# Optimization experiments

Hardware: AMD Instinct MI355X
Metric: run time of the kernel (lower is better)

## Reference

```python
"""Two-layer hybrid decoder trunk: parallel gated token mixers + dense SwiGLU.

Each layer:
  h = RMSNorm(x)
  one combined input projection h @ w_in -> [q | k | v | u,v (SGU) | branch gate logits]
  branch A: causal sliding-window GQA (window 128) with QK-norm, rotary (theta 1e4)
            and learned per-head attention sinks, computed over banded 128-blocks
  branch B: chunked causal spatial gating unit (gMLP): u * (tril(W_s) v_norm + b),
            chunks of 128 positions, one 128x128 W_s per channel group
  each branch is projected to D_MODEL, merged by per-channel sigmoid gates
  (one gate per branch, computed from h), then one output projection; residual add.
  h2 = RMSNorm(x); x += SwiGLU(h2); residual add.
Input x: (BATCH, SEQ, D_MODEL) float32.  Output: (BATCH, SEQ, D_MODEL).
"""
import jax, jax.numpy as jnp
from jax import lax

D_MODEL = 2048
BATCH = 4
SEQ = 2048
DEPTH = 2

HEAD_DIM = 64
N_Q_HEADS = 16
N_KV_HEADS = 4
Q_PER_KV = N_Q_HEADS // N_KV_HEADS
ATTN_WIDTH = N_Q_HEADS * HEAD_DIM
KV_WIDTH = N_KV_HEADS * HEAD_DIM
WINDOW = 128
BLOCK = 128
ROPE_THETA = 10000.0
SGU_GROUPS = 8
SGU_GROUP_DIM = 128
SGU_WIDTH = SGU_GROUPS * SGU_GROUP_DIM
CHUNK = 128
N_BRANCHES = 2
D_FF = ((-(-8 * D_MODEL // 3) + 255) // 256) * 256
IN_WIDTH = ATTN_WIDTH + 2 * KV_WIDTH + 2 * SGU_WIDTH + N_BRANCHES * D_MODEL
EPS = 1e-6


def rms_norm(x, g):
    xf = x.astype(jnp.float32)
    y = xf * lax.rsqrt(jnp.mean(xf * xf, axis=-1, keepdims=True) + EPS)
    return (y * g.astype(jnp.float32)).astype(x.dtype)


def rope_tables(seq):
    pos = jnp.arange(seq, dtype=jnp.float32)
    inv_freq = jnp.power(ROPE_THETA, -jnp.arange(0, HEAD_DIM, 2, dtype=jnp.float32) / HEAD_DIM)
    ang = pos[:, None] * inv_freq[None, :]
    return jnp.cos(ang), jnp.sin(ang)


def apply_rope(x, cos, sin):
    xf = x.astype(jnp.float32)
    half = HEAD_DIM // 2
    x1, x2 = xf[..., :half], xf[..., half:]
    c, s = cos[None, :, None, :], sin[None, :, None, :]
    return jnp.concatenate([x1 * c - x2 * s, x2 * c + x1 * s], axis=-1).astype(x.dtype)


def sliding_window_attention(q, k, v, sinks):
    B, S = q.shape[0], q.shape[1]
    nb = S // BLOCK
    qb = q.reshape(B, nb, BLOCK, N_KV_HEADS, Q_PER_KV, HEAD_DIM)
    kb = k.reshape(B, nb, BLOCK, N_KV_HEADS, HEAD_DIM)
    vb = v.reshape(B, nb, BLOCK, N_KV_HEADS, HEAD_DIM)

    def with_prev(t):
        prev = jnp.pad(t[:, :-1], ((0, 0), (1, 0), (0, 0), (0, 0), (0, 0)))
        return jnp.concatenate([prev, t], axis=2)

    kw, vw = with_prev(kb), with_prev(vb)
    scale = HEAD_DIM ** -0.5
    scores = jnp.einsum('bnqhgd,bnkhd->bnhgqk', qb, kw).astype(jnp.float32) * scale
    q_pos = jnp.arange(BLOCK)[:, None] + BLOCK
    k_pos = jnp.arange(2 * BLOCK)[None, :]
    diff = q_pos - k_pos
    band = (diff >= 0) & (diff < WINDOW)
    valid = (jnp.arange(nb)[:, None, None] > 0) | (k_pos >= BLOCK)[None]
    mask = (band[None] & valid)[None, :, None, None]
    scores = jnp.where(mask, scores, -1e30)
    sink = jnp.broadcast_to(
        sinks.astype(jnp.float32).reshape(N_KV_HEADS, Q_PER_KV)[None, None, :, :, None, None],
        scores.shape[:-1] + (1,))
    probs = jax.nn.softmax(jnp.concatenate([scores, sink], axis=-1), axis=-1)[..., :-1]
    out = jnp.einsum('bnhgqk,bnkhd->bnqhgd', probs.astype(v.dtype), vw)
    return out.reshape(B, S, ATTN_WIDTH)


def chunked_sgu(uv, w_s, b_s, ln_g, ln_b):
    B, S = uv.shape[0], uv.shape[1]
    nc = S // CHUNK
    u, v = uv[..., :SGU_WIDTH], uv[..., SGU_WIDTH:]
    vf = v.astype(jnp.float32).reshape(B, S, SGU_GROUPS, SGU_GROUP_DIM)
    mu = jnp.mean(vf, axis=-1, keepdims=True)
    var = jnp.mean(jnp.square(vf - mu), axis=-1, keepdims=True)
    vn = ((vf - mu) * lax.rsqrt(var + EPS) * ln_g.reshape(SGU_GROUPS, SGU_GROUP_DIM)
          + ln_b.reshape(SGU_GROUPS, SGU_GROUP_DIM)).astype(v.dtype)
    vc = vn.reshape(B, nc, CHUNK, SGU_GROUPS, SGU_GROUP_DIM)
    tri = jnp.tril(jnp.ones((CHUNK, CHUNK), dtype=bool))
    w = jnp.where(tri[None], w_s, jnp.zeros_like(w_s))
    s = jnp.einsum('gij,bnjgd->bnigd', w, vc) + jnp.transpose(b_s)[None, None, :, :, None]
    return u * s.reshape(B, S, SGU_WIDTH)


def setup_inputs(seed: int = 0) -> dict:
    key = jax.random.key(seed)
    ks = jax.random.split(key, 17)
    D = D_MODEL

    def nrm(k, shape, scale):
        return jax.random.normal(k, shape, jnp.float32) * scale

    return {
        "x": nrm(ks[0], (BATCH, SEQ, D), 1.0),
        "mix_norm": 1.0 + nrm(ks[1], (DEPTH, D), 0.02),
        "w_in": nrm(ks[2], (DEPTH, D, IN_WIDTH), D ** -0.5),
        "q_norm": 1.0 + nrm(ks[3], (DEPTH, HEAD_DIM), 0.02),
        "k_norm": 1.0 + nrm(ks[4], (DEPTH, HEAD_DIM), 0.02),
        "sinks": nrm(ks[5], (DEPTH, N_Q_HEADS), 0.5),
        "sgu_ln_g": 1.0 + nrm(ks[6], (DEPTH, SGU_WIDTH), 0.02),
        "sgu_ln_b": nrm(ks[7], (DEPTH, SGU_WIDTH), 0.02),
        "w_spatial": nrm(ks[8], (DEPTH, SGU_GROUPS, CHUNK, CHUNK), 0.5 * CHUNK ** -0.5),
        "b_spatial": 1.0 + nrm(ks[9], (DEPTH, SGU_GROUPS, CHUNK), 0.02),
        "w_attn_branch": nrm(ks[10], (DEPTH, ATTN_WIDTH, D), ATTN_WIDTH ** -0.5),
        "w_sgu_branch": nrm(ks[11], (DEPTH, SGU_WIDTH, D), SGU_WIDTH ** -0.5),
        "w_out": nrm(ks[12], (DEPTH, D, D), D ** -0.5),
        "ffn_norm": 1.0 + nrm(ks[13], (DEPTH, D), 0.02),
        "w_gate": nrm(ks[14], (DEPTH, D, D_FF), D ** -0.5),
        "w_up": nrm(ks[15], (DEPTH, D, D_FF), D ** -0.5),
        "w_down": nrm(ks[16], (DEPTH, D_FF, D), D_FF ** -0.5),
    }


def reference(x, mix_norm, w_in, q_norm, k_norm, sinks, sgu_ln_g, sgu_ln_b, w_spatial,
              b_spatial, w_attn_branch, w_sgu_branch, w_out, ffn_norm, w_gate, w_up, w_down):
    B, S = x.shape[0], x.shape[1]
    cos, sin = rope_tables(S)
    cuts = [ATTN_WIDTH, ATTN_WIDTH + KV_WIDTH, ATTN_WIDTH + 2 * KV_WIDTH,
            ATTN_WIDTH + 2 * KV_WIDTH + 2 * SGU_WIDTH]
    for l in range(DEPTH):
        h = rms_norm(x, mix_norm[l])
        proj = h @ w_in[l]
        q, k, v, uv, gate_logits = jnp.split(proj, cuts, axis=-1)
        q = apply_rope(rms_norm(q.reshape(B, S, N_Q_HEADS, HEAD_DIM), q_norm[l]), cos, sin)
        k = apply_rope(rms_norm(k.reshape(B, S, N_KV_HEADS, HEAD_DIM), k_norm[l]), cos, sin)
        v = v.reshape(B, S, N_KV_HEADS, HEAD_DIM)
        branch_a = sliding_window_attention(q, k, v, sinks[l]) @ w_attn_branch[l]
        branch_b = chunked_sgu(jax.nn.gelu(uv), w_spatial[l], b_spatial[l],
                               sgu_ln_g[l], sgu_ln_b[l]) @ w_sgu_branch[l]
        gates = jax.nn.sigmoid(gate_logits)
        merged = gates[..., :D_MODEL] * branch_a + gates[..., D_MODEL:] * branch_b
        x = x + merged @ w_out[l]
        h2 = rms_norm(x, ffn_norm[l])
        x = x + (jax.nn.silu(h2 @ w_gate[l]) * (h2 @ w_up[l])) @ w_down[l]
    return x
```

## Files before the change

### kernel.hip

```cpp
#include <hip/hip_runtime.h>
#include <hip/hip_cooperative_groups.h>
#include <cstdio>
#include <cstdint>
namespace cg = cooperative_groups;

#ifndef MK_ONE_LAUNCH
#define MK_ONE_LAUNCH 1
#endif

namespace pg8 {
#define PG8_LAS __attribute__((address_space(3)))
typedef unsigned short bf16_t;
typedef short bf16x8 __attribute__((ext_vector_type(8)));
typedef float f32x4 __attribute__((ext_vector_type(4)));
typedef unsigned u32x4 __attribute__((ext_vector_type(4)));
typedef unsigned u32x2 __attribute__((ext_vector_type(2)));
constexpr int BM = 256, BK = 64, HALF = 128, HTB = HALF * BK * 2  , STAGE_BYTES = 8 * HTB, NXCD = 8, WGM = 4;

__host__ __device__ __forceinline__ int lds_byte(int r, int c) { const int st = (r >> 4) * 2 + (c >> 5), rr = r & 15, cc = c & 31, ob = rr * 64 + cc * 2; return st * 1024 + (ob ^ (((ob >> 9) & 1) << 5)); }
__host__ __device__ __forceinline__ void stage_rc(int b, int& R, int& C) { const int st = b / 1024, sb = b % 1024, swz = sb ^ (((sb >> 9) & 1) << 5); R = (st >> 1) * 16 + swz / 64; C = (st & 1) * 32 + (swz % 64) / 2; }
__host__ __device__ __forceinline__ int perm32(int rho) { const int n = rho >> 4, i = rho & 15; return 8 * (i >> 2) + 4 * n + (i & 3); }

struct Unit { int pm, pn, part; };
struct Gemm { const bf16_t* A; const bf16_t* Bt; const bf16_t* A1; const bf16_t* Bt1; int M, N, K; };

struct StaticOrder {
    int nM, nN, nwg, G, c, dual;
    __host__ __device__ void init(int M, int N, int G_, int c_, int dual_) { nM = M / BM; nN = N / BM; nwg = nM * nN; G = G_; c = c_; dual = dual_; }
    __host__ __device__ bool next(int i, Unit& u) const {
        const int ii = dual ? (i >> 1) : i; u.part = dual ? (i & 1) : 0;
        const long L = (long)ii * G + c; if (L >= nwg) return false;
        int wgid = (int)L; { const int q = nwg / NXCD, r = nwg % NXCD, xcd = wgid % NXCD, off = wgid / NXCD; wgid = (xcd < r ? xcd * (q + 1) : r * (q + 1) + (xcd - r) * q) + off; }
        const int nig = WGM * nN, gid = wgid / nig, fm = gid * WGM, gsz = (nM - fm) < WGM ? (nM - fm) : WGM;
        u.pm = fm + ((wgid % nig) % gsz); u.pn = (wgid % nig) / gsz; return true;
    }
    __device__ __forceinline__ void a_ready(const Unit&) const {}
    __device__ __forceinline__ void done(const Unit&) const {}
};

__device__ __forceinline__ unsigned cvt_pk_bf16(float lo, float hi) { unsigned r; asm volatile("v_cvt_pk_bf16_f32 %0, %1, %2" : "=v"(r) : "v"(lo), "v"(hi)); return r; }
__device__ __forceinline__ void st16_wt(void* p, u32x4 v) { asm volatile("global_store_dwordx4 %0, %1, off sc1\n\ts_nop 1" :: "v"(p), "v"(v) : "memory"); }
__device__ __forceinline__ float bf_lo(unsigned w) { return __uint_as_float(w << 16); }
__device__ __forceinline__ float bf_hi(unsigned w) { return __uint_as_float(w & 0xffff0000u); }
__device__ __forceinline__ float sigmoid_f(float v) { return __builtin_amdgcn_rcpf(1.0f + __expf(-v)); }
__device__ __forceinline__ float gelu_f(float x) { const float y2 = 1.5957691216057308f * x * (1.0f + 0.044715f * x * x); return x * sigmoid_f(y2); }

constexpr int D_MODEL = 2048, IN_W = 7680, D_FF = 5632, MROWS = 8192, SEQ = 2048;
constexpr int C_K = 1024, C_V = 1280, C_U = 1536, C_VS = 2560, C_GA = 3584, C_GB = 5632;
constexpr float EPS = 1e-6f;

struct EpiProj {
    static constexpr bool PERM = true, AFTER_DRAIN = false, CHAIN = false;
    bf16_t* O; const float* ssq; const PG8_LAS float* rs; int pm0;
    __device__ __forceinline__ void operator()(const f32x4 (&acc)[2][2][4][2], const Unit& u, int wr, int wc, int fr, int fq) const {
        const int row0 = u.pm * BM + wr * 64 + fr, col0 = u.pn * BM + wc * 32 + 8 * fq; const bool sig = u.pn >= 14;
        float rr[2][4];
        if (u.pm == pm0) {
#pragma unroll
            for (int ai = 0; ai < 2; ++ai)
#pragma unroll
                for (int m = 0; m < 4; ++m) rr[ai][m] = rs[ai * HALF + wr * 64 + m * 16 + fr];
        } else {
#pragma unroll
            for (int ai = 0; ai < 2; ++ai)
#pragma unroll
                for (int m = 0; m < 4; ++m) { const float* p = ssq + (size_t)(2 * fq) * MROWS + row0 + ai * HALF + m * 16; rr[ai][m] = p[0] + p[MROWS]; }
#pragma unroll
            for (int ai = 0; ai < 2; ++ai)
#pragma unroll
                for (int m = 0; m < 4; ++m) { float t = rr[ai][m]; t += __shfl_xor(t, 16); t += __shfl_xor(t, 32); rr[ai][m] = rsqrtf(t * (1.0f / D_MODEL) + EPS); }
        }
#pragma unroll
        for (int ai = 0; ai < 2; ++ai)
#pragma unroll
            for (int m = 0; m < 4; ++m) { const int row = row0 + ai * HALF + m * 16; const float r = rr[ai][m]; bf16_t* rowp = O + (size_t)row * IN_W + col0;
#pragma unroll
                for (int bj = 0; bj < 2; ++bj) { f32x4 v0 = acc[ai][bj][m][0] * r, v1 = acc[ai][bj][m][1] * r;
                    if (sig) {
#pragma unroll
                        for (int j = 0; j < 4; ++j) { v0[j] = sigmoid_f(v0[j]); v1[j] = sigmoid_f(v1[j]); } }
                    u32x4 w; w.x = cvt_pk_bf16(v0[0], v0[1]); w.y = cvt_pk_bf16(v0[2], v0[3]); w.z = cvt_pk_bf16(v1[0], v1[1]); w.w = cvt_pk_bf16(v1[2], v1[3]);
                    if (sig) st16_wt(rowp + bj * HALF, w); else *(u32x4*)(rowp + bj * HALF) = w; } }
    }
};
struct EpiMerge {
    static constexpr bool PERM = true, AFTER_DRAIN = false, CHAIN = true;
    const bf16_t* P; bf16_t* O;
    __device__ __forceinline__ void operator()(f32x4 (&acc)[2][2][4][2], const Unit& u, int wr, int wc, int fr, int fq) const {
        const int row0 = u.pm * BM + wr * 64 + fr, col0 = u.pn * BM + wc * 32 + 8 * fq;
#pragma unroll
        for (int ai = 0; ai < 2; ++ai)
#pragma unroll
            for (int mp = 0; mp < 2; ++mp) {
                u32x4 ga[2][2], gb[2][2];
#pragma unroll
                for (int mm = 0; mm < 2; ++mm)
#pragma unroll
                    for (int bj = 0; bj < 2; ++bj) { const bf16_t* gp = P + (size_t)(row0 + ai * HALF + (2 * mp + mm) * 16) * IN_W + col0 + bj * HALF;
                        gb[mm][bj] = *(const u32x4*)(gp + C_GB); ga[mm][bj] = *(const u32x4*)(gp + (u.part ? C_GB : C_GA)); }
#pragma unroll
                for (int mm = 0; mm < 2; ++mm)
#pragma unroll
                    for (int bj = 0; bj < 2; ++bj) { const int m = 2 * mp + mm, row = row0 + ai * HALF + m * 16, col = col0 + bj * HALF; const u32x4 a = ga[mm][bj], b = gb[mm][bj];
                        f32x4 a0, a1, b0, b1; a0[0] = bf_lo(a.x); a0[1] = bf_hi(a.x); a0[2] = bf_lo(a.y); a0[3] = bf_hi(a.y); a1[0] = bf_lo(a.z); a1[1] = bf_hi(a.z); a1[2] = bf_lo(a.w); a1[3] = bf_hi(a.w);
                        b0[0] = bf_lo(b.x); b0[1] = bf_hi(b.x); b0[2] = bf_lo(b.y); b0[3] = bf_hi(b.y); b1[0] = bf_lo(b.z); b1[1] = bf_hi(b.z); b1[2] = bf_lo(b.w); b1[3] = bf_hi(b.w);
#pragma unroll
                        for (int j = 0; j < 4; ++j) { b0[j] = fmaxf(b0[j], 1e-30f); b1[j] = fmaxf(b1[j], 1e-30f); }
                        if (u.part == 0) {
#pragma unroll
                            for (int j = 0; j < 4; ++j) { acc[ai][bj][m][0][j] *= a0[j] * __builtin_amdgcn_rcpf(b0[j]); acc[ai][bj][m][1][j] *= a1[j] * __builtin_amdgcn_rcpf(b1[j]); }
                        } else { const f32x4 v0 = acc[ai][bj][m][0] * b0, v1 = acc[ai][bj][m][1] * b1;
                            u32x4 w; w.x = cvt_pk_bf16(v0[0], v0[1]); w.y = cvt_pk_bf16(v0[2], v0[3]); w.z = cvt_pk_bf16(v1[0], v1[1]); w.w = cvt_pk_bf16(v1[2], v1[3]);
                            *(u32x4*)(O + (size_t)row * D_MODEL + col) = w; } } }
    }
};
struct EpiRes {
    static constexpr bool PERM = true, AFTER_DRAIN = false, CHAIN = false;
    float* Xout; bf16_t* XB; float* ssq_out; int aux; PG8_LAS float* red;
    __device__ __forceinline__ void operator()(const f32x4 (&acc)[2][2][4][2], const Unit& u, int wr, int wc, int fr, int fq) const {
        const int row0 = u.pm * BM + wr * 64 + fr, col0 = u.pn * BM + wc * 32 + 8 * fq;
#pragma unroll
        for (int ai = 0; ai < 2; ++ai) {
            u32x4 xw[4][2];
#pragma unroll
            for (int m = 0; m < 4; ++m)
#pragma unroll
                for (int bj = 0; bj < 2; ++bj) xw[m][bj] = *(const u32x4*)(XB + (size_t)(row0 + ai * HALF + m * 16) * D_MODEL + col0 + bj * HALF);
#pragma unroll
            for (int m = 0; m < 4; ++m) { const int row = row0 + ai * HALF + m * 16; float ss = 0.f;
#pragma unroll
                for (int bj = 0; bj < 2; ++bj) { const size_t o = (size_t)row * D_MODEL + col0 + bj * HALF; const u32x4 t = xw[m][bj];
                    f32x4 v0, v1; v0[0] = bf_lo(t.x); v0[1] = bf_hi(t.x); v0[2] = bf_lo(t.y); v0[3] = bf_hi(t.y); v1[0] = bf_lo(t.z); v1[1] = bf_hi(t.z); v1[2] = bf_lo(t.w); v1[3] = bf_hi(t.w);
                    v0 = v0 + acc[ai][bj][m][0]; v1 = v1 + acc[ai][bj][m][1];
                    if (aux) { u32x4 w; w.x = cvt_pk_bf16(v0[0], v0[1]); w.y = cvt_pk_bf16(v0[2], v0[3]); w.z = cvt_pk_bf16(v1[0], v1[1]); w.w = cvt_pk_bf16(v1[2], v1[3]);
                        *(u32x4*)(XB + o) = w;
                        ss += (v0[0] * v0[0] + v0[1] * v0[1]) + (v0[2] * v0[2] + v0[3] * v0[3]) + (v1[0] * v1[0] + v1[1] * v1[1]) + (v1[2] * v1[2] + v1[3] * v1[3]); }
                    else { *(f32x4*)(Xout + o) = v0; *(f32x4*)(Xout + o + 4) = v1; } }
                if (aux) { ss += __shfl_xor(ss, 16); ss += __shfl_xor(ss, 32); if (fq == 0) red[(ai * HALF + wr * 64 + m * 16 + fr) * 4 + wc] = ss; } } }
        if (aux) {
            asm volatile("s_waitcnt lgkmcnt(0)" ::: "memory"); __builtin_amdgcn_s_barrier(); asm volatile("" ::: "memory");
            const int t = (wr * 4 + wc) * 64 + fq * 16 + fr;
            if (t < BM) { const f32x4 p = *(const PG8_LAS f32x4*)(red + 4 * t); ssq_out[(size_t)u.pn * MROWS + u.pm * BM + t] = (p[0] + p[1]) + (p[2] + p[3]); }
        }
    }
};
struct EpiSwiglu {
    static constexpr bool PERM = true, AFTER_DRAIN = false, CHAIN = false;
    bf16_t* O; const float* ssq; const PG8_LAS float* rs; int pm0;
    __device__ __forceinline__ void operator()(const f32x4 (&acc)[2][2][4][2], const Unit& u, int wr, int wc, int fr, int fq) const {
        const int row0 = u.pm * BM + wr * 64 + fr, col0 = u.pn * HALF + wc * 32 + 8 * fq;
        float rr[2][4];
        if (u.pm == pm0) {
#pragma unroll
            for (int ai = 0; ai < 2; ++ai)
#pragma unroll
                for (int m = 0; m < 4; ++m) rr[ai][m] = rs[ai * HALF + wr * 64 + m * 16 + fr];
        } else {
#pragma unroll
            for (int ai = 0; ai < 2; ++ai)
#pragma unroll
                for (int m = 0; m < 4; ++m) { const float* p = ssq + (size_t)(2 * fq) * MROWS + row0 + ai * HALF + m * 16; rr[ai][m] = p[0] + p[MROWS]; }
#pragma unroll
            for (int ai = 0; ai < 2; ++ai)
#pragma unroll
                for (int m = 0; m < 4; ++m) { float t = rr[ai][m]; t += __shfl_xor(t, 16); t += __shfl_xor(t, 32); rr[ai][m] = rsqrtf(t * (1.0f / D_MODEL) + EPS); }
        }
#pragma unroll
        for (int ai = 0; ai < 2; ++ai)
#pragma unroll
            for (int m = 0; m < 4; ++m) { const int row = row0 + ai * HALF + m * 16; const float r = rr[ai][m];
                float o[8];
#pragma unroll
                for (int n = 0; n < 2; ++n)
#pragma unroll
                    for (int j = 0; j < 4; ++j) { const float g = acc[ai][0][m][n][j] * r, up = acc[ai][1][m][n][j] * r; o[4 * n + j] = g * sigmoid_f(g) * up; }
                u32x4 w; w.x = cvt_pk_bf16(o[0], o[1]); w.y = cvt_pk_bf16(o[2], o[3]); w.z = cvt_pk_bf16(o[4], o[5]); w.w = cvt_pk_bf16(o[6], o[7]);
                *(u32x4*)(O + (size_t)row * D_FF + col0) = w; }
    }
};

template <class Epi, class Sched, bool ALIGN_EPI = false, bool SP2 = false>
__device__ __forceinline__ void gemm_phase(PG8_LAS unsigned char* lds, const Gemm g, const Sched& S, const Epi& E) {
    int tid_ = threadIdx.x; asm volatile("" : "+v"(tid_));
    const int tid = tid_, wid = __builtin_amdgcn_readfirstlane(tid >> 6), lane = tid & 63, wr = wid >> 2, wc = wid & 3, fr = lane & 15, fq = lane >> 4;
    const int K = g.K, nt = K / BK;
    unsigned voffA[2], voffB[2];
#pragma unroll
    for (int i = 0; i < 2; ++i) { int R, C; stage_rc(tid * 16 + i * 8192, R, C); const int Rb = Epi::PERM ? ((R & ~31) + perm32(R & 31)) : R;
        voffA[i] = (unsigned)(R * K + C) * 2u; voffB[i] = (unsigned)(Rb * K + C) * 2u; }
    const size_t kstep = (size_t)(BK * 2);
    const size_t hstep = (size_t)HALF * K * 2;
    const size_t tstep = 2 * hstep;
    const unsigned ldsw = (unsigned)wid * 1024u;
    const int aoff = lds_byte(wr * 64 + fr, fq * 8), boff = lds_byte(wc * 32 + fr, fq * 8);
#define PG8_SA(b, h) (((b) * 2 + (h)) * HTB)
#define PG8_SB(b, h) ((4 + (b) * 2 + (h)) * HTB)
#define PG8_STAGE(bufoff, gbase, voff) do { _Pragma("unroll") for (int _i = 0; _i < 2; ++_i) \
        __builtin_amdgcn_global_load_lds((const unsigned*)((const char*)(gbase) + (voff)[_i]), (PG8_LAS unsigned*)(lds + (bufoff) + ldsw + _i * 8192), 16, 0, 0); } while (0)
#define PG8_LDA(dst, b, h) do { _Pragma("unroll") for (int m = 0; m < 4; ++m) _Pragma("unroll") for (int k = 0; k < 2; ++k) dst[m][k] = *(const PG8_LAS bf16x8*)(lds + PG8_SA(b, h) + aoff + m * 2048 + k * 1024); } while (0)
#define PG8_LDB(dst, b, h) do { _Pragma("unroll") for (int n = 0; n < 2; ++n) _Pragma("unroll") for (int k = 0; k < 2; ++k) dst[n][k] = *(const PG8_LAS bf16x8*)(lds + PG8_SB(b, h) + boff + n * 2048 + k * 1024); } while (0)
#define PG8_MMA(ai, bj, At, Bt) do { __builtin_amdgcn_s_setprio(1); _Pragma("unroll") for (int m = 0; m < 4; ++m) _Pragma("unroll") for (int n = 0; n < 2; ++n) _Pragma("unroll") for (int k = 0; k < 2; ++k) \
        acc[ai][bj][m][n] = __builtin_amdgcn_mfma_f32_16x16x32_bf16(Bt[n][k], At[m][k], acc[ai][bj][m][n], 0, 0, 0); __builtin_amdgcn_s_setprio(0); } while (0)
#define PG8_WAIT_V(n) asm volatile("s_waitcnt vmcnt(" #n ")" ::: "memory")
#define PG8_WAIT_L(n) asm volatile("s_waitcnt lgkmcnt(" #n ")" ::: "memory")
#define PG8_BAR __builtin_amdgcn_s_barrier()
#define PG8_SCHED __builtin_amdgcn_sched_barrier(0)
    Unit cur, nxt; int ui = 0;
    if (!S.next(0, cur)) return;
    f32x4 acc[2][2][4][2];
#pragma unroll
    for (int a = 0; a < 2; ++a)
#pragma unroll
        for (int b = 0; b < 2; ++b)
#pragma unroll
            for (int m = 0; m < 4; ++m)
#pragma unroll
                for (int n = 0; n < 2; ++n) acc[a][b][m][n] = (f32x4){0.f, 0.f, 0.f, 0.f};
    bf16x8 At[4][2], B0[2][2], B1[2][2];
    const char* cA = (const char*)(cur.part ? g.A1 : g.A) + (size_t)cur.pm * tstep; const char* cB = (const char*)(cur.part ? g.Bt1 : g.Bt) + (size_t)cur.pn * tstep;
    S.a_ready(cur);
    if constexpr (SP2) {
        PG8_STAGE(PG8_SB(0, 0), cB, voffB); PG8_STAGE(PG8_SB(0, 1), cB + hstep, voffB); PG8_STAGE(PG8_SA(0, 0), cA, voffA); PG8_STAGE(PG8_SA(0, 1), cA + hstep, voffA);
        if (wr == 1) PG8_BAR;
        PG8_WAIT_V(2); PG8_BAR;
        PG8_STAGE(PG8_SB(1, 0), cB + kstep, voffB); PG8_STAGE(PG8_SA(1, 0), cA + kstep, voffA); PG8_STAGE(PG8_SB(1, 1), cB + hstep + kstep, voffB);
        PG8_WAIT_V(6); PG8_BAR;
    } else {
        PG8_STAGE(PG8_SB(0, 0), cB, voffB); PG8_STAGE(PG8_SA(0, 0), cA, voffA); PG8_STAGE(PG8_SB(0, 1), cB + hstep, voffB); PG8_STAGE(PG8_SA(0, 1), cA + hstep, voffA);
        if (wr == 1) PG8_BAR;
        PG8_WAIT_V(4); PG8_BAR;
        PG8_STAGE(PG8_SB(1, 0), cB + kstep, voffB); PG8_STAGE(PG8_SA(1, 0), cA + kstep, voffA); PG8_STAGE(PG8_SB(1, 1), cB + hstep + kstep, voffB);
        PG8_WAIT_V(6); PG8_BAR;
    }
    for (;;) {
        const bool has_next = S.next(ui + 1, nxt);
        const char* nA = has_next ? (const char*)(nxt.part ? g.A1 : g.A) + (size_t)nxt.pm * tstep : cA; const char* nB = has_next ? (const char*)(nxt.part ? g.Bt1 : g.Bt) + (size_t)nxt.pn * tstep : cB;
        for (int t = 0; t < nt; t += 2) {
            const bool last = (t == nt - 2);
            const char* a1 = cA + (size_t)(t + 1) * kstep;
            const char* a2 = last ? nA : cA + (size_t)(t + 2) * kstep; const char* b2 = last ? nB : cB + (size_t)(t + 2) * kstep;
            const char* a3 = a2 + kstep; const char* b3 = b2 + kstep;
            if (last && has_next) S.a_ready(nxt);
            if constexpr (SP2) {
            PG8_LDB(B0, 0, 0); PG8_LDB(B1, 0, 1); PG8_SCHED; PG8_LDA(At, 0, 0); PG8_STAGE(PG8_SA(1, 1), a1 + hstep, voffA);
            PG8_WAIT_V(8); PG8_WAIT_L(0); PG8_BAR; PG8_MMA(0, 0, At, B0); PG8_MMA(0, 1, At, B1); PG8_BAR; PG8_SCHED;
            PG8_LDA(At, 0, 1); PG8_STAGE(PG8_SB(0, 0), b2, voffB); PG8_STAGE(PG8_SB(0, 1), b2 + hstep, voffB); PG8_STAGE(PG8_SA(0, 0), a2, voffA);
            PG8_WAIT_V(8); PG8_WAIT_L(0); PG8_BAR; PG8_MMA(1, 0, At, B0); PG8_MMA(1, 1, At, B1); PG8_BAR; PG8_SCHED;
            PG8_LDB(B0, 1, 0); PG8_LDB(B1, 1, 1); PG8_SCHED; PG8_LDA(At, 1, 0); PG8_STAGE(PG8_SA(0, 1), a2 + hstep, voffA);
            PG8_WAIT_V(8); PG8_WAIT_L(0); PG8_BAR; PG8_MMA(0, 0, At, B0); PG8_MMA(0, 1, At, B1); PG8_BAR; PG8_SCHED;
            PG8_LDA(At, 1, 1); PG8_STAGE(PG8_SB(1, 0), b3, voffB); PG8_STAGE(PG8_SB(1, 1), b3 + hstep, voffB); PG8_STAGE(PG8_SA(1, 0), a3, voffA);
            PG8_WAIT_V(8); PG8_WAIT_L(0); PG8_BAR; PG8_MMA(1, 0, At, B0); PG8_MMA(1, 1, At, B1); PG8_BAR; PG8_SCHED;
            } else {
            PG8_LDB(B0, 0, 0); PG8_SCHED; PG8_LDA(At, 0, 0); PG8_STAGE(PG8_SA(1, 1), a1 + hstep, voffA);
            PG8_WAIT_L(8); PG8_BAR; PG8_WAIT_L(0); PG8_MMA(0, 0, At, B0); PG8_BAR; PG8_SCHED;
            PG8_LDB(B1, 0, 1); PG8_STAGE(PG8_SB(0, 0), b2, voffB);
            PG8_BAR; PG8_WAIT_L(0); PG8_MMA(0, 1, At, B1); PG8_BAR;
            PG8_LDA(At, 0, 1); PG8_STAGE(PG8_SA(0, 0), a2, voffA);
            PG8_BAR; PG8_WAIT_L(0); PG8_MMA(1, 0, At, B0); PG8_BAR; PG8_SCHED;
            PG8_STAGE(PG8_SB(0, 1), b2 + hstep, voffB);
            PG8_WAIT_V(6); PG8_BAR; PG8_MMA(1, 1, At, B1); PG8_BAR;
            PG8_LDB(B0, 1, 0); PG8_SCHED; PG8_LDA(At, 1, 0); PG8_STAGE(PG8_SA(0, 1), a2 + hstep, voffA);
            PG8_WAIT_L(8); PG8_BAR; PG8_WAIT_L(0); PG8_MMA(0, 0, At, B0); PG8_BAR; PG8_SCHED;
            PG8_LDB(B1, 1, 1); PG8_STAGE(PG8_SB(1, 0), b3, voffB);
            PG8_BAR; PG8_WAIT_L(0); PG8_MMA(0, 1, At, B1); PG8_BAR;
            PG8_LDA(At, 1, 1); PG8_STAGE(PG8_SA(1, 0), a3, voffA);
            PG8_BAR; PG8_WAIT_L(0); PG8_MMA(1, 0, At, B0); PG8_BAR; PG8_SCHED;
            PG8_STAGE(PG8_SB(1, 1), b3 + hstep, voffB);
            PG8_WAIT_V(6); PG8_BAR; PG8_MMA(1, 1, At, B1); PG8_BAR;
            }
        }
        if constexpr (ALIGN_EPI) { if (wr == 0) PG8_BAR; }
        if constexpr (!Epi::AFTER_DRAIN) { E(acc, cur, wr, wc, fr, fq); S.done(cur); }
        if (!has_next) break;
        if (!(Epi::CHAIN && cur.part == 0)) {
#pragma unroll
        for (int a = 0; a < 2; ++a)
#pragma unroll
            for (int b = 0; b < 2; ++b)
#pragma unroll
                for (int m = 0; m < 4; ++m)
#pragma unroll
                    for (int n = 0; n < 2; ++n) acc[a][b][m][n] = (f32x4){0.f, 0.f, 0.f, 0.f};
        }
        cur = nxt; cA = nA; cB = nB; ++ui;
        if constexpr (ALIGN_EPI) { if (wr == 1) PG8_BAR; }
    }
    PG8_WAIT_V(0);
    if constexpr (!ALIGN_EPI) { if (wr == 0) PG8_BAR; }
    PG8_BAR;
    if constexpr (Epi::AFTER_DRAIN) { E.fused(acc, cur, wr, wc, fr, fq, lds, wid, lane); S.done(cur); }
#undef PG8_SA
#undef PG8_SB
#undef PG8_STAGE
#undef PG8_LDA
#undef PG8_LDB
#undef PG8_MMA
#undef PG8_WAIT_V
#undef PG8_WAIT_L
#undef PG8_BAR
#undef PG8_SCHED
}
}

using pg8::bf16_t; using pg8::bf16x8; using pg8::f32x4; using pg8::u32x4; using pg8::u32x2; using pg8::cvt_pk_bf16; using pg8::bf_lo; using pg8::bf_hi; using pg8::gelu_f;
#define LAS __attribute__((address_space(3)))
typedef short s16x4 __attribute__((ext_vector_type(4)));

constexpr int NTHREADS = 512, NWAVES = 8;
constexpr int LDS_BYTES = 147456;
constexpr int DEPTH = 2;
constexpr int NPHASES = 1 + 6 * DEPTH;
static_assert(DEPTH == 2, "the weight-conversion schedule (masks) is written for two layers");
constexpr size_t MiB = 1u << 20;
constexpr size_t WS_SSQ = 0;
constexpr size_t WS_COS = 256 * 1024, WS_SIN = 512 * 1024;
constexpr size_t WS_BAR = 768 * 1024, BAR_BYTES = 16384;
constexpr int LDS_CTL_OFF = 141312;
constexpr size_t WS_WIN = 2 * MiB, SZ_WIN = 30 * MiB;
constexpr size_t WS_WA = 62 * MiB, SZ_WA = 4 * MiB;
constexpr size_t WS_WB = 70 * MiB, SZ_WB = 4 * MiB;
constexpr size_t WS_WO = 78 * MiB, SZ_WO = 8 * MiB;
constexpr size_t WS_WGU = 94 * MiB, SZ_WGU = 44 * MiB;
constexpr size_t WS_WD = 182 * MiB, SZ_WD = 22 * MiB;
constexpr size_t WS_XB = 226 * MiB;
constexpr size_t WS_PROJ = 258 * MiB;
constexpr size_t WS_ATT = 378 * MiB;
constexpr size_t WS_SGU = 394 * MiB;
constexpr size_t WS_MRG = 410 * MiB;
constexpr size_t WS_TMP = 442 * MiB;
constexpr size_t WS_ACT = WS_PROJ;
constexpr size_t WS_PART = 506 * MiB;
constexpr size_t WS_END = 507 * MiB;

struct Args { const float* in[17]; float* out; unsigned char* ws; int ph_lo, ph_hi; };

__device__ __forceinline__ float wave_sum(float v) {
#pragma unroll
    for (int o = 1; o < 64; o <<= 1) v += __shfl_xor(v, o);
    return v;
}

__device__ __forceinline__ void tr_item(const float* __restrict__ W, int K, int N, bf16_t* WT, const float* __restrict__ kscale, int rowmode, int item, int lane) {
    const int nblk = N >> 5, kb = item / nblk, nb = item - kb * nblk;
    const int c = lane >> 3, q = lane & 7, k0 = kb * 64 + c * 8, n0 = nb * 32 + q * 4;
    f32x4 v[8];
#pragma unroll
    for (int i = 0; i < 8; ++i) v[i] = __builtin_nontemporal_load((const f32x4*)(W + (size_t)(k0 + i) * N + n0));
    if (kscale) { const f32x4 s0 = *(const f32x4*)(kscale + k0), s1 = *(const f32x4*)(kscale + k0 + 4);
#pragma unroll
        for (int i = 0; i < 4; ++i) { v[i] = v[i] * s0[i]; v[4 + i] = v[4 + i] * s1[i]; } }
    const int drow = rowmode == 0 ? n0 : (((n0 >> 7) << 8) + (n0 & 127) + (rowmode == 2 ? 128 : 0));
#pragma unroll
    for (int e = 0; e < 4; ++e) { u32x4 o; o.x = cvt_pk_bf16(v[0][e], v[1][e]); o.y = cvt_pk_bf16(v[2][e], v[3][e]); o.z = cvt_pk_bf16(v[4][e], v[5][e]); o.w = cvt_pk_bf16(v[6][e], v[7][e]);
        pg8::st16_wt(WT + (size_t)(drow + e) * K + k0, o); }
}

__device__ __forceinline__ void p0_prologue(const Args& a, int gw, int NGW, int lane, unsigned mask, bool do_x, unsigned fmask = 0u, int flo = 0, int fhi = 16) {
    unsigned char* ws = a.ws;
    int base = 0;
#pragma unroll 1
    for (int mi = 0; mi < 7 * DEPTH; ++mi) {
        if (!((mask >> mi) & 1u)) continue;
        const int l = mi / 7, kind = mi - 7 * l;
        const float* W; const float* ks = nullptr; bf16_t* WT; int K, N, rm = 0;
        if (kind == 0)      { W = a.in[2] + (size_t)l * 2048 * 7680;  K = 2048; N = 7680; WT = (bf16_t*)(ws + WS_WIN + l * SZ_WIN); ks = a.in[1] + l * 2048; }
        else if (kind == 1) { W = a.in[10] + (size_t)l * 1024 * 2048; K = 1024; N = 2048; WT = (bf16_t*)(ws + WS_WA + l * SZ_WA); }
        else if (kind == 2) { W = a.in[11] + (size_t)l * 1024 * 2048; K = 1024; N = 2048; WT = (bf16_t*)(ws + WS_WB + l * SZ_WB); }
        else if (kind == 3) { W = a.in[12] + (size_t)l * 2048 * 2048; K = 2048; N = 2048; WT = (bf16_t*)(ws + WS_WO + l * SZ_WO); }
        else if (kind == 4) { W = a.in[14] + (size_t)l * 2048 * 5632; K = 2048; N = 5632; WT = (bf16_t*)(ws + WS_WGU + l * SZ_WGU); ks = a.in[13] + l * 2048; rm = 1; }
        else if (kind == 5) { W = a.in[15] + (size_t)l * 2048 * 5632; K = 2048; N = 5632; WT = (bf16_t*)(ws + WS_WGU + l * SZ_WGU); ks = a.in[13] + l * 2048; rm = 2; }
        else                { W = a.in[16] + (size_t)l * 5632 * 2048; K = 5632; N = 2048; WT = (bf16_t*)(ws + WS_WD + l * SZ_WD); }
        const int nitems = (K >> 6) * (N >> 5);
        int ilo = 0, ihi = nitems; if ((fmask >> mi) & 1u) { ilo = (nitems * flo) >> 4; ihi = (nitems * fhi) >> 4; }
        const int cnt = ihi - ilo;
        int first = (gw - base) % NGW; if (first < 0) first += NGW;
        for (int it = first; it < cnt; it += NGW) tr_item(W, K, N, WT, ks, rm, ilo + it, lane);
        base = (base + cnt) % NGW;
    }
    if (!do_x) return;
    const float* x = a.in[0]; bf16_t* XB = (bf16_t*)(ws + WS_XB); float* SSQ = (float*)(ws + WS_PART);
    for (int row = gw; row < pg8::MROWS; row += NGW) {
        const f32x4* xr = (const f32x4*)(x + (size_t)row * 2048) + lane; u32x2* xo = (u32x2*)(XB + (size_t)row * 2048) + lane; float ss = 0.f;
#pragma unroll
        for (int j = 0; j < 8; ++j) { const f32x4 v = xr[64 * j]; ss += (v[0] * v[0] + v[1] * v[1]) + (v[2] * v[2] + v[3] * v[3]); u32x2 o; o.x = cvt_pk_bf16(v[0], v[1]); o.y = cvt_pk_bf16(v[2], v[3]); xo[64 * j] = o; }
        ss = wave_sum(ss); if (lane < 8) SSQ[(size_t)lane * pg8::MROWS + row] = lane == 0 ? ss : 0.f;
    }
    const int gt = gw * 64 + lane, NGT = NGW * 64;
    float* COS = (float*)(ws + WS_COS); float* SIN = (float*)(ws + WS_SIN);
    for (int i = gt; i < pg8::SEQ * 32; i += NGT) {
        const int pos = i >> 5, f = i & 31;
        float invf = 1.0f; { float m8 = 1.0f;
            const int hi = f >> 3, lo = f & 7; const double c1 = 0.7498942093324559; double p = 1.0; for (int t = 0; t < lo; ++t) p *= c1; double d = 1.0; for (int t = 0; t < hi; ++t) d *= 0.1; invf = (float)(p * d); (void)m8; }
        const float angf = (float)pos * invf;
        const double ang = (double)angf;
        const double qd = __builtin_rint(ang * 0.6366197723675814); const int qi = (int)qd;
        const double r = (ang - qd * 1.5707963267948966) - qd * 6.123233995736766e-17, r2 = r * r;
        double sp = r * (1.0 + r2 * (-1.0 / 6 + r2 * (1.0 / 120 + r2 * (-1.0 / 5040 + r2 * (1.0 / 362880 + r2 * (-1.0 / 39916800 + r2 * (1.0 / 6227020800.0 + r2 * (-1.0 / 1307674368000.0))))))));
        double cp = 1.0 + r2 * (-0.5 + r2 * (1.0 / 24 + r2 * (-1.0 / 720 + r2 * (1.0 / 40320 + r2 * (-1.0 / 3628800 + r2 * (1.0 / 479001600 + r2 * (-1.0 / 87178291200.0 + r2 * (1.0 / 20922789888000.0))))))));
        double s, c; switch (qi & 3) { case 0: s = sp; c = cp; break; case 1: s = cp; c = -sp; break; case 2: s = -sp; c = -cp; break; default: s = -cp; c = sp; break; }
        COS[i] = (float)c; SIN[i] = (float)s;
    }
}

constexpr int KS_STRIDE = 144, VT_STRIDE = 528, KS_BYTES = 256 * KS_STRIDE, VT_BYTES = 64 * VT_STRIDE, VN_STRIDE = 272, VN_OFF0 = 71680, VN_BYTES = 128 * VN_STRIDE, VN_OFF1 = VN_OFF0 + VN_BYTES;
static_assert(KS_BYTES + VT_BYTES <= VN_OFF0 && VN_OFF1 + VN_BYTES <= LDS_CTL_OFF, "P2 LDS map");
#define MFMA16(a, b, c) __builtin_amdgcn_mfma_f32_16x16x32_bf16((a), (b), (c), 0, 0, 0)
__device__ __forceinline__ void unpack8(const u32x4 w, float* f) { f[0] = bf_lo(w.x); f[1] = bf_hi(w.x); f[2] = bf_lo(w.y); f[3] = bf_hi(w.y); f[4] = bf_lo(w.z); f[5] = bf_hi(w.z); f[6] = bf_lo(w.w); f[7] = bf_hi(w.w); }

__device__ __forceinline__ void p2_block(LAS unsigned char* lds, const bf16_t* __restrict__ PROJ, bf16_t* __restrict__ ATT, bf16_t* __restrict__ SGU, const float* __restrict__ qn, const float* __restrict__ kn,
                                         const float* __restrict__ sinks, const float* __restrict__ COS, const float* __restrict__ SIN, const float* __restrict__ lng, const float* __restrict__ lnb,
                                         const float* __restrict__ wsp, const float* __restrict__ bsp, int item, int tid) {
    asm volatile("" : "+v"(tid));
    const int b = item >> 6, n = (item >> 2) & 15, kvh = item & 3;
    const int lane = tid & 63, w = __builtin_amdgcn_readfirstlane(tid >> 6), fr = lane & 15, fq = lane >> 4;
    LAS unsigned char* KS = lds; LAS unsigned char* VT = lds + KS_BYTES;
    const int g = w >> 1, rbase = (w & 1) * 64, hq = kvh * 4 + g;
    const int kk = tid >> 1, h = tid & 1, s = n * 128 - 128 + kk, sc = s < 0 ? 0 : s;
    const bf16_t* rowp = PROJ + (size_t)(b * pg8::SEQ + sc) * pg8::IN_W;
    const bf16_t* kp = rowp + pg8::C_K + kvh * 64 + 16 * h;
    const u32x4 ka = *(const u32x4*)kp, kb = *(const u32x4*)(kp + 8), kc = *(const u32x4*)(kp + 32), kd = *(const u32x4*)(kp + 40);
    const bf16_t* vp = rowp + pg8::C_V + kvh * 64 + 32 * h;
    u32x4 vv[4];
#pragma unroll
    for (int c4 = 0; c4 < 4; ++c4) vv[c4] = *(const u32x4*)(vp + 8 * c4);
    const int sp_ = tid >> 2, q4 = tid & 3;
    u32x4 sv[2][4];
    const bf16_t* svsrc = PROJ + ((size_t)b * pg8::SEQ + n * 128 + sp_) * pg8::IN_W + pg8::C_VS + (2 * kvh) * 128 + 32 * q4;
#pragma unroll
    for (int c4 = 0; c4 < 4; ++c4) sv[0][c4] = *(const u32x4*)(svsrc + 8 * c4);
    u32x4 qa[4], qb[4];
#pragma unroll
    for (int c = 0; c < 2; ++c) { const bf16_t* qp = PROJ + ((size_t)b * pg8::SEQ + n * 128 + rbase + 16 * c + fr) * pg8::IN_W + hq * 64 + 8 * fq; qa[c] = *(const u32x4*)qp; qb[c] = *(const u32x4*)(qp + 32); }
    {
        const float valid = s < 0 ? 0.f : 1.f;
        float x1[16], x2[16]; unpack8(ka, x1); unpack8(kb, x1 + 8); unpack8(kc, x2); unpack8(kd, x2 + 8);
        float ss = 0.f;
#pragma unroll
        for (int j = 0; j < 16; ++j) ss += x1[j] * x1[j] + x2[j] * x2[j];
        ss += __shfl_xor(ss, 1);
        const float rinv = rsqrtf(ss * (1.0f / 64.0f) + pg8::EPS) * valid;
        const float* cp = COS + sc * 32 + 16 * h; const float* sp = SIN + sc * 32 + 16 * h;
        float o1[16], o2[16];
#pragma unroll
        for (int j = 0; j < 16; ++j) { const float a1 = x1[j] * rinv * kn[16 * h + j], a2 = x2[j] * rinv * kn[32 + 16 * h + j], c = cp[j], sn = sp[j]; o1[j] = a1 * c - a2 * sn; o2[j] = a2 * c + a1 * sn; }
        LAS unsigned char* kdst = KS + kk * KS_STRIDE + 32 * h;
        u32x4 w0, w1;
        w0.x = cvt_pk_bf16(o1[0], o1[1]); w0.y = cvt_pk_bf16(o1[2], o1[3]); w0.z = cvt_pk_bf16(o1[4], o1[5]); w0.w = cvt_pk_bf16(o1[6], o1[7]);
        w1.x = cvt_pk_bf16(o1[8], o1[9]); w1.y = cvt_pk_bf16(o1[10], o1[11]); w1.z = cvt_pk_bf16(o1[12], o1[13]); w1.w = cvt_pk_bf16(o1[14], o1[15]);
        *(LAS u32x4*)kdst = w0; *(LAS u32x4*)(kdst + 16) = w1;
        w0.x = cvt_pk_bf16(o2[0], o2[1]); w0.y = cvt_pk_bf16(o2[2], o2[3]); w0.z = cvt_pk_bf16(o2[4], o2[5]); w0.w = cvt_pk_bf16(o2[6], o2[7]);
        w1.x = cvt_pk_bf16(o2[8], o2[9]); w1.y = cvt_pk_bf16(o2[10], o2[11]); w1.z = cvt_pk_bf16(o2[12], o2[13]); w1.w = cvt_pk_bf16(o2[14], o2[15]);
        *(LAS u32x4*)(kdst + 64) = w0; *(LAS u32x4*)(kdst + 80) = w1;
#pragma unroll
        for (int c4 = 0; c4 < 4; ++c4) { u32x4 t = vv[c4]; if (s < 0) t = (u32x4){0u, 0u, 0u, 0u};
            LAS unsigned char* vd = VT + (32 * h + 8 * c4) * VT_STRIDE + kk * 2;
            *(LAS unsigned short*)(vd + 0 * VT_STRIDE) = (unsigned short)(t.x & 0xffffu); *(LAS unsigned short*)(vd + 1 * VT_STRIDE) = (unsigned short)(t.x >> 16);
            *(LAS unsigned short*)(vd + 2 * VT_STRIDE) = (unsigned short)(t.y & 0xffffu); *(LAS unsigned short*)(vd + 3 * VT_STRIDE) = (unsigned short)(t.y >> 16);
            *(LAS unsigned short*)(vd + 4 * VT_STRIDE) = (unsigned short)(t.z & 0xffffu); *(LAS unsigned short*)(vd + 5 * VT_STRIDE) = (unsigned short)(t.z >> 16);
            *(LAS unsigned short*)(vd + 6 * VT_STRIDE) = (unsigned short)(t.w & 0xffffu); *(LAS unsigned short*)(vd + 7 * VT_STRIDE) = (unsigned short)(t.w >> 16); }
    }
#pragma unroll
    for (int gi = 0; gi < 2; ++gi) {
        const int gg = 2 * kvh + gi;
        if (gi == 0) {
#pragma unroll
            for (int c4 = 0; c4 < 4; ++c4) sv[1][c4] = *(const u32x4*)(svsrc + 128 + 8 * c4); }
        float v[32];
#pragma unroll
        for (int c4 = 0; c4 < 4; ++c4) unpack8(sv[gi][c4], v + 8 * c4);
        float sm = 0.f;
#pragma unroll
        for (int j = 0; j < 32; ++j) { v[j] = gelu_f(v[j]); sm += v[j]; }
        sm += __shfl_xor(sm, 1); sm += __shfl_xor(sm, 2);
        const float mu = sm * (1.0f / 128.0f); float q = 0.f;
#pragma unroll
        for (int j = 0; j < 32; ++j) { v[j] -= mu; q += v[j] * v[j]; }
        q += __shfl_xor(q, 1); q += __shfl_xor(q, 2);
        const float rstd = rsqrtf(q * (1.0f / 128.0f) + pg8::EPS);
        const float* gp = lng + gg * 128 + 32 * q4; const float* bp = lnb + gg * 128 + 32 * q4;
        LAS unsigned char* dst = lds + (gi ? VN_OFF1 : VN_OFF0) + (32 * q4) * VN_STRIDE + sp_ * 2;
#pragma unroll
        for (int j = 0; j < 32; j += 2) { const unsigned pk = cvt_pk_bf16(v[j] * rstd * gp[j] + bp[j], v[j + 1] * rstd * gp[j + 1] + bp[j + 1]);
            *(LAS unsigned short*)(dst + j * VN_STRIDE) = (unsigned short)(pk & 0xffffu); *(LAS unsigned short*)(dst + (j + 1) * VN_STRIDE) = (unsigned short)(pk >> 16); }
    }
    __syncthreads();
#pragma unroll
    for (int c = 2; c < 4; ++c) { const bf16_t* qp = PROJ + ((size_t)b * pg8::SEQ + n * 128 + rbase + 16 * c + fr) * pg8::IN_W + hq * 64 + 8 * fq; qa[c] = *(const u32x4*)qp; qb[c] = *(const u32x4*)(qp + 32); }
    const float sink = sinks[hq];
    constexpr float LOG2E = 1.4426950408889634f;
#pragma unroll
    for (int c = 0; c < 4; ++c) {
        const int i0 = rbase + 16 * c, irow = i0 + fr, pos = n * 128 + irow; const size_t grow = (size_t)b * pg8::SEQ + pos;
        bf16x8 qf0, qf1;
        {
            float x1[8], x2[8]; unpack8(qa[c], x1); unpack8(qb[c], x2);
            float ss = 0.f;
#pragma unroll
            for (int j = 0; j < 8; ++j) ss += x1[j] * x1[j] + x2[j] * x2[j];
            ss += __shfl_xor(ss, 16); ss += __shfl_xor(ss, 32);
            const float rinv = rsqrtf(ss * (1.0f / 64.0f) + pg8::EPS) * 0.125f;
            const float* cp = COS + pos * 32 + 8 * fq; const float* sp = SIN + pos * 32 + 8 * fq;
            float o1[8], o2[8];
#pragma unroll
            for (int j = 0; j < 8; ++j) { const float a1 = x1[j] * rinv * qn[8 * fq + j], a2 = x2[j] * rinv * qn[32 + 8 * fq + j], cc = cp[j], sn = sp[j]; o1[j] = a1 * cc - a2 * sn; o2[j] = a2 * cc + a1 * sn; }
            u32x4 w0, w1;
            w0.x = cvt_pk_bf16(o1[0], o1[1]); w0.y = cvt_pk_bf16(o1[2], o1[3]); w0.z = cvt_pk_bf16(o1[4], o1[5]); w0.w = cvt_pk_bf16(o1[6], o1[7]);
            w1.x = cvt_pk_bf16(o2[0], o2[1]); w1.y = cvt_pk_bf16(o2[2], o2[3]); w1.z = cvt_pk_bf16(o2[4], o2[5]); w1.w = cvt_pk_bf16(o2[6], o2[7]);
            qf0 = __builtin_bit_cast(bf16x8, w0); qf1 = __builtin_bit_cast(bf16x8, w1);
        }
        const int t0 = (i0 >> 4) < 6 ? (i0 >> 4) : 6;
        f32x4 sc_[10];
        const LAS unsigned char* kbase = KS + (16 * t0 + fr) * KS_STRIDE + 16 * fq;
#pragma unroll
        for (int t = 0; t < 10; ++t) { const bf16x8 k0 = *(const LAS bf16x8*)(kbase + t * 16 * KS_STRIDE), k1 = *(const LAS bf16x8*)(kbase + t * 16 * KS_STRIDE + 64);
            f32x4 z = (f32x4){0.f, 0.f, 0.f, 0.f}; z = MFMA16(k0, qf0, z); sc_[t] = MFMA16(k1, qf1, z); }
        float mx = -1e30f;
#pragma unroll
        for (int t = 0; t < 10; ++t)
// ... 235 lines not shown
```

Baseline: 1.731 ms.

## Interleave gate-logit columns and precompute gate ratio in input projection epilogue

The input-projection weight transpose now interleaves the two branch gate-logit column blocks, so each output tile holds matching gate-A and gate-B columns. The sigmoid epilogue can then compute sigA/sigB and sigB together and store those two values. The merge epilogue drops the division, clamping and second gate load, reading one pre-combined value per element. This trims epilogue ALU work and memory reads, at the cost of a tighter coupling between weight layout and consumer indexing, and an fminf clamp that changes the edge-case numerics.

```diff
diff --git a/kernel.hip b/kernel.hip
--- a/kernel.hip
+++ b/kernel.hip
@@ -74,13 +74,22 @@
         for (int ai = 0; ai < 2; ++ai)
 #pragma unroll
             for (int m = 0; m < 4; ++m) { const int row = row0 + ai * HALF + m * 16; const float r = rr[ai][m]; bf16_t* rowp = O + (size_t)row * IN_W + col0;
-#pragma unroll
-                for (int bj = 0; bj < 2; ++bj) { f32x4 v0 = acc[ai][bj][m][0] * r, v1 = acc[ai][bj][m][1] * r;
-                    if (sig) {
-#pragma unroll
-                        for (int j = 0; j < 4; ++j) { v0[j] = sigmoid_f(v0[j]); v1[j] = sigmoid_f(v1[j]); } }
+                if (sig) {
+                    const float c1 = r * -1.4426950408889634f; f32x4 ra[2], gb[2];
+#pragma unroll
+                    for (int n = 0; n < 2; ++n)
+#pragma unroll
+                        for (int j = 0; j < 4; ++j) { const float da = 1.0f + __builtin_amdgcn_exp2f(acc[ai][0][m][n][j] * c1), db = fminf(1.0f + __builtin_amdgcn_exp2f(acc[ai][1][m][n][j] * c1), 1e30f);
+                            ra[n][j] = db * __builtin_amdgcn_rcpf(da); gb[n][j] = __builtin_amdgcn_rcpf(db); }
+                    u32x4 w; w.x = cvt_pk_bf16(ra[0][0], ra[0][1]); w.y = cvt_pk_bf16(ra[0][2], ra[0][3]); w.z = cvt_pk_bf16(ra[1][0], ra[1][1]); w.w = cvt_pk_bf16(ra[1][2], ra[1][3]);
+                    *(u32x4*)rowp = w;
+                    w.x = cvt_pk_bf16(gb[0][0], gb[0][1]); w.y = cvt_pk_bf16(gb[0][2], gb[0][3]); w.z = cvt_pk_bf16(gb[1][0], gb[1][1]); w.w = cvt_pk_bf16(gb[1][2], gb[1][3]);
+                    *(u32x4*)(rowp + HALF) = w;
+                } else {
+#pragma unroll
+                for (int bj = 0; bj < 2; ++bj) { const f32x4 v0 = acc[ai][bj][m][0] * r, v1 = acc[ai][bj][m][1] * r;
                     u32x4 w; w.x = cvt_pk_bf16(v0[0], v0[1]); w.y = cvt_pk_bf16(v0[2], v0[3]); w.z = cvt_pk_bf16(v1[0], v1[1]); w.w = cvt_pk_bf16(v1[2], v1[3]);
-                    if (sig) st16_wt(rowp + bj * HALF, w); else *(u32x4*)(rowp + bj * HALF) = w; } }
+                    *(u32x4*)(rowp + bj * HALF) = w; } } }
     }
 };
 struct EpiMerge {
@@ -88,30 +97,23 @@
     const bf16_t* P; bf16_t* O;
     __device__ __forceinline__ void operator()(f32x4 (&acc)[2][2][4][2], const Unit& u, int wr, int wc, int fr, int fq) const {
         const int row0 = u.pm * BM + wr * 64 + fr, col0 = u.pn * BM + wc * 32 + 8 * fq;
-#pragma unroll
-        for (int ai = 0; ai < 2; ++ai)
-#pragma unroll
-            for (int mp = 0; mp < 2; ++mp) {
-                u32x4 ga[2][2], gb[2][2];
-#pragma unroll
-                for (int mm = 0; mm < 2; ++mm)
-#pragma unroll
-                    for (int bj = 0; bj < 2; ++bj) { const bf16_t* gp = P + (size_t)(row0 + ai * HALF + (2 * mp + mm) * 16) * IN_W + col0 + bj * HALF;
-                        gb[mm][bj] = *(const u32x4*)(gp + C_GB); ga[mm][bj] = *(const u32x4*)(gp + (u.part ? C_GB : C_GA)); }
-#pragma unroll
-                for (int mm = 0; mm < 2; ++mm)
-#pragma unroll
-                    for (int bj = 0; bj < 2; ++bj) { const int m = 2 * mp + mm, row = row0 + ai * HALF + m * 16, col = col0 + bj * HALF; const u32x4 a = ga[mm][bj], b = gb[mm][bj];
-                        f32x4 a0, a1, b0, b1; a0[0] = bf_lo(a.x); a0[1] = bf_hi(a.x); a0[2] = bf_lo(a.y); a0[3] = bf_hi(a.y); a1[0] = bf_lo(a.z); a1[1] = bf_hi(a.z); a1[2] = bf_lo(a.w); a1[3] = bf_hi(a.w);
-                        b0[0] = bf_lo(b.x); b0[1] = bf_hi(b.x); b0[2] = bf_lo(b.y); b0[3] = bf_hi(b.y); b1[0] = bf_lo(b.z); b1[1] = bf_hi(b.z); b1[2] = bf_lo(b.w); b1[3] = bf_hi(b.w);
-#pragma unroll
-                        for (int j = 0; j < 4; ++j) { b0[j] = fmaxf(b0[j], 1e-30f); b1[j] = fmaxf(b1[j], 1e-30f); }
-                        if (u.part == 0) {
-#pragma unroll
-                            for (int j = 0; j < 4; ++j) { acc[ai][bj][m][0][j] *= a0[j] * __builtin_amdgcn_rcpf(b0[j]); acc[ai][bj][m][1][j] *= a1[j] * __builtin_amdgcn_rcpf(b1[j]); }
-                        } else { const f32x4 v0 = acc[ai][bj][m][0] * b0, v1 = acc[ai][bj][m][1] * b1;
-                            u32x4 w; w.x = cvt_pk_bf16(v0[0], v0[1]); w.y = cvt_pk_bf16(v0[2], v0[3]); w.z = cvt_pk_bf16(v1[0], v1[1]); w.w = cvt_pk_bf16(v1[2], v1[3]);
-                            *(u32x4*)(O + (size_t)row * D_MODEL + col) = w; } } }
+        const int gcol = C_GA + u.pn * 512 + (u.part ? HALF : 0) + wc * 32 + 8 * fq;
+#pragma unroll
+        for (int ai = 0; ai < 2; ++ai) {
+            u32x4 gw[4][2];
+#pragma unroll
+            for (int m = 0; m < 4; ++m)
+#pragma unroll
+                for (int bj = 0; bj < 2; ++bj) gw[m][bj] = *(const u32x4*)(P + (size_t)(row0 + ai * HALF + m * 16) * IN_W + gcol + bj * 256);
+#pragma unroll
+            for (int m = 0; m < 4; ++m)
+#pragma unroll
+                for (int bj = 0; bj < 2; ++bj) { const int row = row0 + ai * HALF + m * 16, col = col0 + bj * HALF; const u32x4 g = gw[m][bj];
+                    f32x4 g0, g1; g0[0] = bf_lo(g.x); g0[1] = bf_hi(g.x); g0[2] = bf_lo(g.y); g0[3] = bf_hi(g.y); g1[0] = bf_lo(g.z); g1[1] = bf_hi(g.z); g1[2] = bf_lo(g.w); g1[3] = bf_hi(g.w);
+                    if (u.part == 0) { acc[ai][bj][m][0] = acc[ai][bj][m][0] * g0; acc[ai][bj][m][1] = acc[ai][bj][m][1] * g1; }
+                    else { const f32x4 v0 = acc[ai][bj][m][0] * g0, v1 = acc[ai][bj][m][1] * g1;
+                        u32x4 w; w.x = cvt_pk_bf16(v0[0], v0[1]); w.y = cvt_pk_bf16(v0[2], v0[3]); w.z = cvt_pk_bf16(v1[0], v1[1]); w.w = cvt_pk_bf16(v1[2], v1[3]);
+                        *(u32x4*)(O + (size_t)row * D_MODEL + col) = w; } } }
     }
 };
 struct EpiRes {
@@ -349,7 +351,10 @@
     if (kscale) { const f32x4 s0 = *(const f32x4*)(kscale + k0), s1 = *(const f32x4*)(kscale + k0 + 4);
 #pragma unroll
         for (int i = 0; i < 4; ++i) { v[i] = v[i] * s0[i]; v[4 + i] = v[4 + i] * s1[i]; } }
-    const int drow = rowmode == 0 ? n0 : (((n0 >> 7) << 8) + (n0 & 127) + (rowmode == 2 ? 128 : 0));
+    int drow;
+    if (rowmode == 0) drow = n0;
+    else if (rowmode == 3) { const int g = n0 - pg8::C_GA; drow = g < 0 ? n0 : pg8::C_GA + (((g & 2047) >> 7) << 8) + ((g >> 11) << 7) + (g & 127); }
+    else drow = ((n0 >> 7) << 8) + (n0 & 127) + (rowmode == 2 ? 128 : 0);
 #pragma unroll
     for (int e = 0; e < 4; ++e) { u32x4 o; o.x = cvt_pk_bf16(v[0][e], v[1][e]); o.y = cvt_pk_bf16(v[2][e], v[3][e]); o.z = cvt_pk_bf16(v[4][e], v[5][e]); o.w = cvt_pk_bf16(v[6][e], v[7][e]);
         pg8::st16_wt(WT + (size_t)(drow + e) * K + k0, o); }
@@ -363,7 +368,7 @@
         if (!((mask >> mi) & 1u)) continue;
         const int l = mi / 7, kind = mi - 7 * l;
         const float* W; const float* ks = nullptr; bf16_t* WT; int K, N, rm = 0;
-        if (kind == 0)      { W = a.in[2] + (size_t)l * 2048 * 7680;  K = 2048; N = 7680; WT = (bf16_t*)(ws + WS_WIN + l * SZ_WIN); ks = a.in[1] + l * 2048; }
+        if (kind == 0)      { W = a.in[2] + (size_t)l * 2048 * 7680;  K = 2048; N = 7680; WT = (bf16_t*)(ws + WS_WIN + l * SZ_WIN); ks = a.in[1] + l * 2048; rm = 3; }
         else if (kind == 1) { W = a.in[10] + (size_t)l * 1024 * 2048; K = 1024; N = 2048; WT = (bf16_t*)(ws + WS_WA + l * SZ_WA); }
         else if (kind == 2) { W = a.in[11] + (size_t)l * 1024 * 2048; K = 1024; N = 2048; WT = (bf16_t*)(ws + WS_WB + l * SZ_WB); }
         else if (kind == 3) { W = a.in[12] + (size_t)l * 2048 * 2048; K = 2048; N = 2048; WT = (bf16_t*)(ws + WS_WO + l * SZ_WO); }
```

New measurement: 1.709 ms. Within noise of the previous version (-1.3%).
